# Optimization experiments

Measured on AMD Instinct MI355X. Metric: run time of the kernel, lower is better.

## Reference

```python
import math
import jax, jax.numpy as jnp
from jax import lax


D_MODEL = 1024
BATCH = 2
SEQ = 8192
DEPTH = 4

GRID_W = 64
CTX_LEN = 256
LN_EPS = 1e-5

HEAD_DIM = 64
N_HEADS_A = D_MODEL // (2 * HEAD_DIM)
V_DIM = 2 * HEAD_DIM
QK_W = N_HEADS_A * 2 * HEAD_DIM
V_W = N_HEADS_A * V_DIM
ATTN_OUT = V_W
ATTN_SCALE = HEAD_DIM ** -0.5
Q_BLOCK = 128
ROPE_BASE = 10000.0
ROPE_AXIS_PAIRS = HEAD_DIM // 4

CHUNK = 128
SGU_GROUPS = 4
SGU_W = D_MODEL // 2
SGU_GC = SGU_W // SGU_GROUPS

AB_IN = 2 * QK_W + V_W + 2 * SGU_W
AB_OUT = ATTN_OUT + SGU_W
AB_SPLITS = [QK_W, 2 * QK_W, 2 * QK_W + V_W, 2 * QK_W + V_W + SGU_W]

POOL_WINDOWS = (2, 4, 8, 16)
N_POOL_GROUPS = len(POOL_WINDOWS)
POOL_W = D_MODEL
POOL_GC = POOL_W // N_POOL_GROUPS

P_HEADS = 8
N_KEYS = 128
N_EXPERTS = N_KEYS * N_KEYS
P_TOPK = 16
D_KEY = 256
D_KEY_HALF = D_KEY // 2
PEER_BLOCK = 128


def layer_norm(h, g, b):
    h32 = h.astype(jnp.float32)
    mu = jnp.mean(h32, axis=-1, keepdims=True)
    var = jnp.mean(jnp.square(h32 - mu), axis=-1, keepdims=True)
    out = (h32 - mu) * lax.rsqrt(var + LN_EPS) * g.astype(jnp.float32) + b.astype(jnp.float32)
    return out.astype(h.dtype)


def modulate(h, shift, scale):
    return h * (1.0 + scale) + shift


def axial_rope_tables(rows):
    row = jnp.repeat(jnp.arange(rows, dtype=jnp.float32), GRID_W)
    col = jnp.tile(jnp.arange(GRID_W, dtype=jnp.float32), rows)
    inv = ROPE_BASE ** (-jnp.arange(ROPE_AXIS_PAIRS, dtype=jnp.float32) / ROPE_AXIS_PAIRS)
    ang = jnp.concatenate([row[:, None] * inv, col[:, None] * inv], axis=-1)
    return jnp.cos(ang), jnp.sin(ang)


def apply_rope(t, cos, sin):
    t32 = t.astype(jnp.float32)
    half = HEAD_DIM // 2
    a, b = t32[..., :half], t32[..., half:]
    cs = cos[None, :, None, None, :]
    sn = sin[None, :, None, None, :]
    return jnp.concatenate([a * cs - b * sn, a * sn + b * cs], axis=-1).astype(t.dtype)


def diff_attn_block(q, k, v, lam):
    s = jnp.einsum('bqhmd,bkhmd->bhmqk', q, k).astype(jnp.float32) * ATTN_SCALE
    p = jax.nn.softmax(s, axis=-1)
    a = (p[:, :, 0] - lam * p[:, :, 1]).astype(v.dtype)
    return jnp.einsum('bhqk,bkhe->bqhe', a, v)


def head_rms(o, g, lam_init):
    o32 = o.astype(jnp.float32)
    o32 = o32 * lax.rsqrt(jnp.mean(o32 * o32, axis=-1, keepdims=True) + LN_EPS)
    return (o32 * g.astype(jnp.float32) * (1.0 - lam_init)).astype(o.dtype)


def spatial_gate(gu, gv, ln_g, ln_b, w_s, b_s):
    u = jax.nn.gelu(gu)
    v = layer_norm(jax.nn.gelu(gv), ln_g, ln_b)
    bsz, t, _ = v.shape
    v = v.reshape(bsz, t // CHUNK, CHUNK, SGU_GROUPS, SGU_GC)
    s = jnp.einsum('gpq,bnqgc->bnpgc', w_s, v) + b_s.T[:, :, None]
    return u * s.reshape(bsz, t, SGU_W)


def mixer_ab(hx, hc, w_in, w_out, lam_vec, norm_g, sgu_ln_g, sgu_ln_b, sgu_w, sgu_b,
             lam_init, cos, sin, ctx_out):
    bsz, s_len, _ = hx.shape
    c_len = hc.shape[1]
    lq1, lk1, lq2, lk2 = lam_vec.astype(jnp.float32)
    lam = jnp.exp(jnp.sum(lq1 * lk1)) - jnp.exp(jnp.sum(lq2 * lk2)) + lam_init
    q_x, k_x, v_x, gu_x, gv_x = jnp.split(hx @ w_in, AB_SPLITS, axis=-1)
    q_x = apply_rope(q_x.reshape(bsz, s_len, N_HEADS_A, 2, HEAD_DIM), cos, sin)
    k_x = apply_rope(k_x.reshape(bsz, s_len, N_HEADS_A, 2, HEAD_DIM), cos, sin)
    v_x = v_x.reshape(bsz, s_len, N_HEADS_A, V_DIM)
    if ctx_out:
        q_c, k_c, v_c, gu_c, gv_c = jnp.split(hc @ w_in, AB_SPLITS, axis=-1)
    else:
        k_c, v_c = jnp.split(hc @ w_in[:, QK_W:2 * QK_W + V_W], [QK_W], axis=-1)
    k_c = k_c.reshape(bsz, c_len, N_HEADS_A, 2, HEAD_DIM)
    v_c = v_c.reshape(bsz, c_len, N_HEADS_A, V_DIM)
    k_all = jnp.concatenate([k_c, k_x], axis=1)
    v_all = jnp.concatenate([v_c, v_x], axis=1)
    n_blk = s_len // Q_BLOCK
    qb = jnp.moveaxis(q_x.reshape(bsz, n_blk, Q_BLOCK, N_HEADS_A, 2, HEAD_DIM), 1, 0)
    o_x = lax.map(lambda qblk: diff_attn_block(qblk, k_all, v_all, lam), qb)
    o_x = jnp.moveaxis(o_x, 0, 1).reshape(bsz, s_len, N_HEADS_A, V_DIM)
    a_x = head_rms(o_x, norm_g, lam_init).reshape(bsz, s_len, ATTN_OUT)
    g_x = spatial_gate(gu_x, gv_x, sgu_ln_g, sgu_ln_b, sgu_w, sgu_b)
    y_x = jnp.concatenate([a_x, g_x], axis=-1) @ w_out
    if not ctx_out:
        return y_x, None
    q_c = q_c.reshape(bsz, c_len, N_HEADS_A, 2, HEAD_DIM)
    o_c = diff_attn_block(q_c, k_c, v_c, lam)
    a_c = head_rms(o_c, norm_g, lam_init).reshape(bsz, c_len, ATTN_OUT)
    g_c = spatial_gate(gu_c, gv_c, sgu_ln_g, sgu_ln_b, sgu_w, sgu_b)
    y_c = jnp.concatenate([a_c, g_c], axis=-1) @ w_out
    return y_x, y_c


def multiscale_pool(h):
    bsz, t, _ = h.shape
    h32 = h.astype(jnp.float32)
    cs = jnp.concatenate([jnp.zeros((bsz, 1, POOL_W), jnp.float32), jnp.cumsum(h32, axis=1)], axis=1)
    pos = jnp.arange(t)
    outs = []
    for g, w in enumerate(POOL_WINDOWS):
        lo = jnp.clip(pos - w // 2, 0, t)
        hi = jnp.clip(pos + (w - w // 2), 0, t)
        seg = cs[:, :, g * POOL_GC:(g + 1) * POOL_GC]
        cnt = (hi - lo).astype(jnp.float32)[None, :, None]
        outs.append((seg[:, hi] - seg[:, lo]) / cnt)
    pooled = jnp.concatenate(outs, axis=-1)
    return (pooled - h32).astype(h.dtype)


def mixer_pool(h, w_in, w_grp, scale, w_out):
    m = multiscale_pool(h @ w_in)
    bsz, t, _ = m.shape
    m = jnp.einsum('btgc,gce->btge', m.reshape(bsz, t, N_POOL_GROUPS, POOL_GC), w_grp)
    return (m.reshape(bsz, t, POOL_W) * scale) @ w_out


def peer(h, wq, keys, u_tab, v_tab):
    n, d = h.shape
    hb = h.reshape(n // PEER_BLOCK, PEER_BLOCK, d)

    def block(hblk):
        q = (hblk @ wq).reshape(PEER_BLOCK, P_HEADS, 2, D_KEY_HALF)
        s = jnp.einsum('nhpd,hpkd->nhpk', q, keys).astype(jnp.float32)
        top_s, top_i = lax.top_k(s, P_TOPK)
        cand_s = (top_s[:, :, 0, :, None] + top_s[:, :, 1, None, :]).reshape(PEER_BLOCK, P_HEADS, P_TOPK * P_TOPK)
        cand_i = (top_i[:, :, 0, :, None] * N_KEYS + top_i[:, :, 1, None, :]).reshape(PEER_BLOCK, P_HEADS, P_TOPK * P_TOPK)
        best_s, best_pos = lax.top_k(cand_s, P_TOPK)
        idx = jnp.take_along_axis(cand_i, best_pos, axis=-1)
        gate = jax.nn.softmax(best_s, axis=-1)
        u = u_tab[idx]
        v = v_tab[idx]
        act = jax.nn.gelu(jnp.einsum('nd,nhkd->nhk', hblk, u))
        return jnp.einsum('nhk,nhkd->nd', (gate * act).astype(v.dtype), v)

    return lax.map(block, hb).reshape(n, d)


def setup_inputs(seed: int = 0) -> dict:
    key = jax.random.key(seed)
    ks = jax.random.split(key, 24)
    n_even = (DEPTH + 1) // 2
    n_odd = DEPTH // 2
    beta = (8.0 * DEPTH) ** -0.25

    def nrm(k, shape, s):
        return jax.random.normal(k, shape, jnp.float32) * s

    return {
        'x': nrm(ks[0], (BATCH, SEQ, D_MODEL), 1.0),
        'c': nrm(ks[1], (BATCH, D_MODEL), 1.0),
        'ctx': nrm(ks[2], (BATCH, CTX_LEN, D_MODEL), 1.0),
        'c_ctx': nrm(ks[3], (D_MODEL,), 1.0),
        'ada_w': nrm(ks[4], (DEPTH, D_MODEL, 6 * D_MODEL), 0.5 * D_MODEL ** -0.5),
        'ada_b': nrm(ks[5], (DEPTH, 6 * D_MODEL), 0.02),
        'ln_g': 1.0 + nrm(ks[6], (DEPTH, 2, D_MODEL), 0.05),
        'ln_b': nrm(ks[7], (DEPTH, 2, D_MODEL), 0.02),
        'ab_w_in': nrm(ks[8], (n_even, D_MODEL, AB_IN), D_MODEL ** -0.5),
        'ab_w_out': nrm(ks[9], (n_even, AB_OUT, D_MODEL), beta * AB_OUT ** -0.5),
        'diff_lam': nrm(ks[10], (n_even, 4, HEAD_DIM), 0.1),
        'diff_norm_g': 1.0 + nrm(ks[11], (n_even, V_DIM), 0.05),
        'sgu_ln_g': 1.0 + nrm(ks[12], (n_even, SGU_W), 0.05),
        'sgu_ln_b': nrm(ks[13], (n_even, SGU_W), 0.02),
        'sgu_w': nrm(ks[14], (n_even, SGU_GROUPS, CHUNK, CHUNK), CHUNK ** -0.5),
        'sgu_b': 1.0 + nrm(ks[15], (n_even, SGU_GROUPS, CHUNK), 0.1),
        'pool_w_in': nrm(ks[16], (n_odd, D_MODEL, POOL_W), D_MODEL ** -0.5),
        'pool_w_grp': nrm(ks[17], (n_odd, N_POOL_GROUPS, POOL_GC, POOL_GC), POOL_GC ** -0.5),
        'pool_scale': 1.0 + nrm(ks[18], (n_odd, POOL_W), 0.1),
        'pool_w_out': nrm(ks[19], (n_odd, POOL_W, D_MODEL), beta * POOL_W ** -0.5),
        'peer_wq': nrm(ks[20], (DEPTH, D_MODEL, P_HEADS * D_KEY), D_MODEL ** -0.5),
        'peer_keys': nrm(ks[21], (DEPTH, P_HEADS, 2, N_KEYS, D_KEY_HALF), D_KEY_HALF ** -0.5),
        'peer_u': nrm(ks[22], (DEPTH, N_EXPERTS, D_MODEL), D_MODEL ** -0.5),
        'peer_v': nrm(ks[23], (DEPTH, N_EXPERTS, D_MODEL), beta),
    }


def reference(x, c, ctx, c_ctx, ada_w, ada_b, ln_g, ln_b, ab_w_in, ab_w_out, diff_lam,
              diff_norm_g, sgu_ln_g, sgu_ln_b, sgu_w, sgu_b, pool_w_in, pool_w_grp,
              pool_scale, pool_w_out, peer_wq, peer_keys, peer_u, peer_v):
    bsz, s_len, d = x.shape
    c_len = ctx.shape[1]
    rows = s_len // GRID_W
    cos, sin = axial_rope_tables(rows)
    alpha = (2.0 * DEPTH) ** 0.25
    last_ctx_read = 2 * ((DEPTH - 1) // 2)
    silu_c = jax.nn.silu(c)
    silu_cc = jax.nn.silu(c_ctx)
    xs, cs = x, ctx
    for i in range(DEPTH):
        j = i // 2
        even = i % 2 == 0
        ctx_out = i < last_ctx_read
        sh1, sc1, g1, sh2, sc2, g2 = jnp.split((silu_c @ ada_w[i] + ada_b[i])[:, None, :], 6, axis=-1)
        hx = modulate(xs, sh1, sc1)
        if ctx_out or even:
            csh1, csc1, cg1, csh2, csc2, cg2 = jnp.split(silu_cc @ ada_w[i] + ada_b[i], 6, axis=-1)
            hc = modulate(cs, csh1, csc1)
        if even:
            lam_init = 0.8 - 0.6 * math.exp(-0.3 * i)
            yx, yc = mixer_ab(hx, hc, ab_w_in[j], ab_w_out[j], diff_lam[j], diff_norm_g[j],
                              sgu_ln_g[j], sgu_ln_b[j], sgu_w[j], sgu_b[j], lam_init, cos, sin, ctx_out)
        else:
            yx = mixer_pool(hx, pool_w_in[j], pool_w_grp[j], pool_scale[j], pool_w_out[j])
            yc = mixer_pool(hc, pool_w_in[j], pool_w_grp[j], pool_scale[j], pool_w_out[j]) if ctx_out else None
        xs = layer_norm(alpha * xs + g1 * yx, ln_g[i, 0], ln_b[i, 0])
        hx = modulate(xs, sh2, sc2)
        if ctx_out:
            cs = layer_norm(alpha * cs + cg1 * yc, ln_g[i, 0], ln_b[i, 0])
            hc = modulate(cs, csh2, csc2)
            f = peer(jnp.concatenate([hc, hx], axis=1).reshape(-1, d),
                     peer_wq[i], peer_keys[i], peer_u[i], peer_v[i]).reshape(bsz, c_len + s_len, d)
            fc, fx = f[:, :c_len], f[:, c_len:]
# ... rest of the reference not shown
```

## Files before the change

kernel.hip:

```cpp
#include <hip/hip_runtime.h>
#include <hip/hip_cooperative_groups.h>
#include <cstdio>
#include <cstdint>
namespace cg = cooperative_groups;

typedef unsigned short bf16_t;
typedef short bf16x8 __attribute__((ext_vector_type(8)));
typedef float f32x4 __attribute__((ext_vector_type(4)));
typedef unsigned u32x4 __attribute__((ext_vector_type(4)));
typedef unsigned u32x2 __attribute__((ext_vector_type(2)));
typedef float f32x2v __attribute__((ext_vector_type(2)));
typedef __bf16 bf16x2_t __attribute__((ext_vector_type(2)));

constexpr int DM = 1024, NBATCH = 2, SEQ = 8192, CTXL = 256, DEPTH = 4;
constexpr int NLAT = NBATCH * SEQ;
constexpr int NCTX = NBATCH * CTXL;
constexpr int NTOK = NLAT + NCTX;
constexpr int LKV = CTXL + SEQ;
constexpr int NH = 8;
constexpr int NEXP = 16384;
constexpr float LN_EPS = 1e-5f;
constexpr float ALPHA = 1.6817928305074290f;
constexpr float QSCALE = 0.125f * 1.4426950408889634f;

constexpr size_t al256(size_t x) { return (x + 255) / 256 * 256; }
constexpr size_t SZ_TAB = (size_t)DEPTH * NEXP * DM;
constexpr size_t SZ_QKV = (size_t)NBATCH * NH * LKV * 128 * 2;
constexpr size_t SZ_XS = (size_t)NTOK * DM * 4;
constexpr size_t OFF_U8 = 0;
constexpr size_t OFF_V8 = OFF_U8 + SZ_TAB;
constexpr size_t OFF_Q = OFF_V8 + SZ_TAB;
constexpr size_t OFF_K = OFF_Q + SZ_QKV;
constexpr size_t OFF_V = OFF_K + SZ_QKV;
constexpr size_t OFF_XSA = OFF_V + SZ_QKV;
constexpr size_t OFF_XSB = OFF_XSA + SZ_XS;
constexpr size_t OFF_Z = OFF_XSB + SZ_XS;
constexpr size_t OFF_H = OFF_Z + SZ_XS;
constexpr size_t OFF_HB = OFF_H + (size_t)NTOK * DM * 2;
constexpr size_t OFF_CAT = OFF_HB + (size_t)NTOK * DM * 2;
constexpr size_t OFF_GU = OFF_CAT + (size_t)NTOK * 1536 * 2;
constexpr size_t OFF_GV = OFF_GU + (size_t)NTOK * 512 * 2;
constexpr size_t OFF_M1 = OFF_GV + (size_t)NTOK * 512 * 2;
constexpr size_t OFF_M2 = OFF_M1 + (size_t)NTOK * DM * 2;
constexpr size_t OFF_SC = OFF_M2 + (size_t)NTOK * DM * 2;
constexpr size_t OFF_IDX = OFF_SC;
constexpr size_t OFF_GATE = OFF_IDX + (size_t)NTOK * 128 * 4;
constexpr size_t OFF_WIN = OFF_GATE + (size_t)NTOK * 128 * 4;
constexpr size_t OFF_WOUT = OFF_WIN + (size_t)2 * 4096 * 1024 * 2;
constexpr size_t OFF_PIN = OFF_WOUT + (size_t)2 * 1024 * 1536 * 2;
constexpr size_t OFF_POUT = OFF_PIN + (size_t)2 * 1024 * 1024 * 2;
constexpr size_t OFF_WQK = OFF_POUT + (size_t)2 * 1024 * 1024 * 2;
constexpr size_t OFF_MOD = OFF_WQK + (size_t)4 * 2048 * 1024 * 2;
constexpr size_t OFF_MODP = OFF_MOD + al256((size_t)4 * 3 * 6144 * 4);
constexpr size_t OFF_ROPE = OFF_MODP + al256((size_t)2 * 4 * 3 * 6144 * 4);
constexpr size_t OFF_LAM = OFF_ROPE + al256((size_t)128 * 16 * 2 * 4);
constexpr size_t OFF_PART = OFF_LAM + 256;
constexpr size_t OFF_PW = OFF_PART + (size_t)NTOK * 8 * 128 * 4;
constexpr size_t OFF_H8 = OFF_PW + (size_t)NTOK * 128 * 4;
constexpr size_t OFF_BAR = OFF_H8 + (size_t)2 * NTOK * DM;
constexpr size_t WS_END = OFF_BAR + 512 + 8192;

struct KArgs {
  const float* in[24];
  float* out;
  char* ws;
};
struct Params {
  const float* const* in;
  float* out;
  char* ws;
};
enum { IN_x, IN_c, IN_ctx, IN_c_ctx, IN_ada_w, IN_ada_b, IN_ln_g, IN_ln_b, IN_ab_w_in, IN_ab_w_out, IN_diff_lam, IN_diff_norm_g, IN_sgu_ln_g, IN_sgu_ln_b,
       IN_sgu_w, IN_sgu_b, IN_pool_w_in, IN_pool_w_grp, IN_pool_scale, IN_pool_w_out, IN_peer_wq, IN_peer_keys, IN_peer_u, IN_peer_v };
#define AS_GLOBAL(T, ptr) ((T)(__attribute__((address_space(1))) char*)(char*)(ptr))
#define PIN(p, name) AS_GLOBAL(const float*, (p).in[IN_##name])

constexpr int LDS_BYTES = 144 * 1024;

__device__ __forceinline__ int make_tid(int swid) {
  int t;
  asm volatile("v_mbcnt_lo_u32_b32 %0, -1, 0\n\tv_mbcnt_hi_u32_b32 %0, -1, %0" : "=v"(t));
  return (swid << 6) | t;
}
__device__ __forceinline__ int lbid() { int b = blockIdx.x; asm volatile("" : "+s"(b)); return b; }
__device__ __forceinline__ bf16_t f2bf(float f) {
  unsigned u = __float_as_uint(f);
  u += 0x7fffu + ((u >> 16) & 1u);
  return (bf16_t)(u >> 16);
}
__device__ __forceinline__ float bf2f(bf16_t b) { return __uint_as_float(((unsigned)b) << 16); }
__device__ __forceinline__ unsigned pk2(float lo, float hi) { return (unsigned)f2bf(lo) | ((unsigned)f2bf(hi) << 16); }
typedef _Float16 f16x8 __attribute__((ext_vector_type(8)));
// ... 553 lines not shown
      u32x2 w = {pk2h(h[0], h[1]), pk2h(h[2], h[3])};
      *(u32x2*)(H + (size_t)row * DM + col) = w;
    }
  }
}

__device__ void phase_ln(const Params& p, const hstream_t* Zin, hstream_t* XSo, int layer, int lnidx, int nrows, bf16_t* Hout, int mlayer, int msh, int nrows_h, bool final, int tid_) {
  const int wid = __builtin_amdgcn_readfirstlane(tid_ >> 6), lane = tid_ & 63;
  const float* g = PIN(p, ln_g) + (size_t)(layer * 2 + lnidx) * DM;
  const float* bt = PIN(p, ln_b) + (size_t)(layer * 2 + lnidx) * DM;
  for (int row = lbid() * 8 + wid; row < nrows; row += gridDim.x * 8) {
    const int who = who_of_row(row);
    f32x4 v[4];
    float s = 0.f;
#pragma unroll
    for (int i = 0; i < 4; ++i) { v[i] = ld4h(Zin + (size_t)row * DM + i * 256 + lane * 4); s += (v[i][0] + v[i][1]) + (v[i][2] + v[i][3]); }
    const float mu = wave_sum(s, lane) * (1.0f / DM);
    float q = 0.f;
#pragma unroll
    for (int i = 0; i < 4; ++i) { const f32x4 d = v[i] - mu; q += (d[0] * d[0] + d[1] * d[1]) + (d[2] * d[2] + d[3] * d[3]); }
    const float rstd = rsqrtf(wave_sum(q, lane) * (1.0f / DM) + LN_EPS);
#pragma unroll
    for (int i = 0; i < 4; ++i) {
      const int col = i * 256 + lane * 4;
      const f32x4 gg = *(const f32x4*)(g + col), bb = *(const f32x4*)(bt + col);
      const f32x4 xo = (v[i] - mu) * rstd * gg + bb;
      if (final) { *(f32x4*)(p.out + (size_t)row * DM + col) = xo; }
      else {
        st4h(XSo + (size_t)row * DM + col, xo);
        if (row < nrows_h) {
          const f32x4 s1 = *(const f32x4*)(mod_ptr(p, mlayer, who, msh) + col), s2 = *(const f32x4*)(mod_ptr(p, mlayer, who, msh + 1) + col);
          const f32x4 h = xo * (s2 + 1.0f) + s1;
          u32x2 w;
          w = (u32x2){pk2h(h[0], h[1]), pk2h(h[2], h[3])};
          *(u32x2*)(Hout + (size_t)row * DM + col) = w;
          if (lnidx == 0) {
            f32x4 h4;
#pragma unroll
            for (int j = 0; j < 4; ++j) h4[j] = fminf(fmaxf(h[j] * 4.0f, -448.0f), 448.0f);
            const unsigned hi = __builtin_amdgcn_cvt_pk_fp8_f32(h4[2], h4[3], __builtin_amdgcn_cvt_pk_fp8_f32(h4[0], h4[1], 0, false), true);
            const f32x2v b0 = __builtin_amdgcn_cvt_pk_f32_fp8((int)hi, false), b1 = __builtin_amdgcn_cvt_pk_f32_fp8((int)hi, true);
            const unsigned lo = __builtin_amdgcn_cvt_pk_fp8_f32(h4[2] - b1[0], h4[3] - b1[1], __builtin_amdgcn_cvt_pk_fp8_f32(h4[0] - b0[0], h4[1] - b0[1], 0, false), true);
            unsigned char* h8 = (unsigned char*)(p.ws + OFF_H8) + (size_t)row * DM + col;
            *(unsigned*)h8 = hi; *(unsigned*)(h8 + (size_t)NTOK * DM) = lo;
          }
        }
      }
    }
  }
}

typedef short s16x4 __attribute__((ext_vector_type(4)));
typedef float f32x16 __attribute__((ext_vector_type(16)));
#define KSWZ(row, colB) ((row) * 256 + ((colB) ^ (((row) & 7) << 4)))
#define SBAR() __builtin_amdgcn_sched_barrier(0)
constexpr float ATT_SCALE = 0.125f, ATT_THR = 8.f;
#ifndef ATT_SDEPTH
#define ATT_SDEPTH 1
#endif
constexpr int SHM_KV = 64 * 128 * 2;
__device__ __forceinline__ int crow(int r, int hi) { return (r & 3) + 8 * (r >> 2) + 4 * hi; }
__device__ __forceinline__ unsigned cvtpk(float lo, float hi) {
  unsigned r; asm volatile("v_cvt_pk_bf16_f32 %0, %1, %2" : "=v"(r) : "v"(lo), "v"(hi)); return r;
}
__device__ __forceinline__ void qkt(f32x16& p0, f32x16& p1, const char* Ks, const bf16x8* qr, int r32, int hi, int m, float negM) {
#pragma unroll
  for (int r = 0; r < 16; ++r) { p0[r] = negM; p1[r] = negM; }
#pragma unroll
  for (int d0 = 0; d0 < 4; ++d0) {
    const int cb = (m * 64 + d0 * 16 + hi * 8) * 2;
    const bf16x8 b0 = *reinterpret_cast<const bf16x8*>(Ks + KSWZ(r32, cb));
    const bf16x8 b1 = *reinterpret_cast<const bf16x8*>(Ks + KSWZ(32 + r32, cb));
    p0 = __builtin_amdgcn_mfma_f32_32x32x16_bf16(b0, qr[d0], p0, 0, 0, 0);
    p1 = __builtin_amdgcn_mfma_f32_32x32x16_bf16(b1, qr[d0], p1, 0, 0, 0);
  }
}
__device__ __forceinline__ int v_st(int k, int c) { const int kk = (k & ~0xC) | ((k & 4) << 1) | ((k & 8) >> 1); return ((kk >> 3) * 4 + (c >> 5)) * 512 + ((kk & 7) * 32 + (c & 31)) * 2; }
__device__ __forceinline__ int v_rd_base(int lane) { return ((lane & 3) << 3) | (((lane >> 2) & 3) << 6) | (((lane >> 4) & 1) << 5) | (((lane >> 5) & 1) << 8); }
// ... 305 lines not shown
    for (int i = 0; i < 8; ++i) S[i] = 0.f;
    {
      const int lo = t0 - h < 0 ? 0 : t0 - h, hi = t0 + h > T ? T : t0 + h;
      for (int q = lo; q < hi; ++q) { float v[8]; ld8h(colp + (size_t)q * 1024, v);
#pragma unroll
        for (int i = 0; i < 8; ++i) S[i] += v[i]; }
    }
    for (int t = t0; t < t0 + 32; ++t) {
      const int lo = t - h < 0 ? 0 : t - h, hi = t + h > T ? T : t + h;
      const float inv = 1.0f / (float)(hi - lo);
      float x[8];
      ld8h(colp + (size_t)t * 1024, x);
      u32x4 w;
#pragma unroll
      for (int i = 0; i < 4; ++i) w[i] = pk2h(S[2 * i] * inv - x[2 * i], S[2 * i + 1] * inv - x[2 * i + 1]);
      *(u32x4*)(M2 + (size_t)(base + t) * 1024 + cg * 8) = w;
      if (t + h < T) { float v[8]; ld8h(colp + (size_t)(t + h) * 1024, v);
#pragma unroll
        for (int i = 0; i < 8; ++i) S[i] += v[i]; }
      if (t - h >= 0) { float v[8]; ld8h(colp + (size_t)(t - h) * 1024, v);
#pragma unroll
        for (int i = 0; i < 8; ++i) S[i] -= v[i]; }
    }
  }
}

__device__ __forceinline__ void fp8x16_to_f32(const u32x4 w, float (&f)[16]) {
#pragma unroll
  for (int q = 0; q < 4; ++q) {
    const f32x2v lo = __builtin_amdgcn_cvt_pk_f32_fp8((int)w[q], false), hi = __builtin_amdgcn_cvt_pk_f32_fp8((int)w[q], true);
    f[4 * q] = lo[0]; f[4 * q + 1] = lo[1]; f[4 * q + 2] = hi[0]; f[4 * q + 3] = hi[1];
  }
}
#define PEER_LOAD_IDS(dst, k) do { const int _t = wv + (k) * nwv; const i32x4* _ip = (const i32x4*)(IDX + ((size_t)g * NTOK + _t) * 16); \
    dst##0 = _ip[0]; dst##1 = _ip[1]; dst##2 = _ip[2]; dst##3 = _ip[3]; } while (0)
#define PEER_GATHER_H0(buf, TAB, id) do { \
    buf[0] = *(const u32x4*)(TAB + (size_t)id##0[0] * 128); buf[1] = *(const u32x4*)(TAB + (size_t)id##0[1] * 128); buf[2] = *(const u32x4*)(TAB + (size_t)id##0[2] * 128); buf[3] = *(const u32x4*)(TAB + (size_t)id##0[3] * 128); \
    buf[4] = *(const u32x4*)(TAB + (size_t)id##1[0] * 128); buf[5] = *(const u32x4*)(TAB + (size_t)id##1[1] * 128); buf[6] = *(const u32x4*)(TAB + (size_t)id##1[2] * 128); buf[7] = *(const u32x4*)(TAB + (size_t)id##1[3] * 128); } while (0)
#define PEER_GATHER_H1(buf, TAB, id) do { \
    buf[0] = *(const u32x4*)(TAB + (size_t)id##2[0] * 128); buf[1] = *(const u32x4*)(TAB + (size_t)id##2[1] * 128); buf[2] = *(const u32x4*)(TAB + (size_t)id##2[2] * 128); buf[3] = *(const u32x4*)(TAB + (size_t)id##2[3] * 128); \
    buf[4] = *(const u32x4*)(TAB + (size_t)id##3[0] * 128); buf[5] = *(const u32x4*)(TAB + (size_t)id##3[1] * 128); buf[6] = *(const u32x4*)(TAB + (size_t)id##3[2] * 128); buf[7] = *(const u32x4*)(TAB + (size_t)id##3[3] * 128); } while (0)

constexpr int PU_WLDS = 16384 + 1024;
__device__ void phase_peer_u(const Params& p, int layer, int nrows, char* shm, int tid_) {
  const int tid = tid_, wid = __builtin_amdgcn_readfirstlane(tid >> 6), lane = tid & 63, bid = lbid();
  const int s = bid & 7, wv = (bid >> 3) * 8 + wid, nwv = (gridDim.x >> 3) * 8;
  const int g = lane >> 3, c = lane & 7;
  const int m16 = lane & 15, kg = lane >> 4;
  const unsigned char* U = (const unsigned char*)(p.ws + OFF_U8) + (size_t)(layer * 8 + s) * NEXP * 128 + c * 16;
  const int* IDX = (const int*)(p.ws + OFF_IDX);
  float* PART = (float*)(p.ws + OFF_PART);
  const int e8 = (kg & 1) * 8;
  const unsigned char* HPa = (const unsigned char*)(p.ws + OFF_H8) + (size_t)(m16 & 1) * NTOK * DM + s * 128 + 32 * kg + e8;
  const unsigned char* HPb = HPa + 8 - 2 * e8;
  const int n = wv < nrows ? (nrows - wv + nwv - 1) / nwv : 0;
  if (n == 0) return;
  char* wl = shm + wid * PU_WLDS;
  const int wa0 = g * 128 + ((c ^ (g >> 1)) << 4), wa1 = (8 + g) * 128 + ((c ^ (4 + (g >> 1))) << 4);
  int ra[4];
#pragma unroll
  for (int j = 0; j < 4; ++j) ra[j] = m16 * 128 + (((2 * kg + (j >> 1)) ^ (m16 >> 1)) << 4) + (((j ^ kg) & 1) << 3);
  i32x4 idc0, idc1, idc2, idc3, idn0, idn1, idn2, idn3;
  u32x4 bufA[8], bufB[8];
  long hc[4], hn[4];
#define PU_HLOAD(h, k) do { const size_t _o = (size_t)(wv + (k) * nwv) * DM; h[0] = *(const long*)(HPa + _o); h[2] = *(const long*)(HPa + _o + 16); \
    h[1] = *(const long*)(HPb + _o); h[3] = *(const long*)(HPb + _o + 16); } while (0)
#define PU_HALF(buf, hb, ab) do { \
    _Pragma("unroll") for (int i = 0; i < 8; ++i) *(u32x4*)(wl + (hb) + (i >> 1) * 2048 + ((i & 1) ? wa1 : wa0)) = buf[i]; \
    asm volatile("" ::: "memory"); \
    _Pragma("unroll") for (int j = 0; j < 4; ++j) { \
      _Pragma("unroll") for (int q = 0; q < 4; ++q) { \
        const long a = *(const long*)(wl + (hb) + q * 2048 + ra[j]); \
        acc[(ab) + q] = __builtin_amdgcn_mfma_f32_16x16x32_fp8_fp8(a, hc[j], acc[(ab) + q], 0, 0, 0); } } } while (0)
  PEER_LOAD_IDS(idc, 0);
  PEER_GATHER_H0(bufA, U, idc); PU_HLOAD(hc, 0);
  if (n > 1) PEER_LOAD_IDS(idn, 1);
  for (int k = 0; k < n; ++k) {
    PEER_GATHER_H1(bufB, U, idc);
    __builtin_amdgcn_sched_barrier(0);
    f32x4 acc[8];
#pragma unroll
    for (int q = 0; q < 8; ++q) acc[q] = (f32x4){0.f, 0.f, 0.f, 0.f};
    PU_HALF(bufA, 0, 0);
    __builtin_amdgcn_sched_barrier(0);
    if (k + 1 < n) { PEER_GATHER_H0(bufA, U, idn); PU_HLOAD(hn, k + 1); }
    idc0 = idn0; idc1 = idn1; idc2 = idn2; idc3 = idn3;
    if (k + 2 < n) PEER_LOAD_IDS(idn, k + 2);
    __builtin_amdgcn_sched_barrier(0);
    PU_HALF(bufB, 8192, 4);
    if (m16 < 2) {
#pragma unroll
      for (int q = 0; q < 8; ++q) *(f32x4*)(wl + 16384 + m16 * 512 + (q * 16 + 4 * kg) * 4) = acc[q];
    }
    asm volatile("" ::: "memory");
    const f32x2v o0 = *(const f32x2v*)(wl + 16384 + lane * 8), o1 = *(const f32x2v*)(wl + 16384 + 512 + lane * 8);
    *(f32x2v*)(PART + ((size_t)(wv + k * nwv) * 8 + s) * 128 + lane * 2) = o0 + o1;
#pragma unroll
    for (int j = 0; j < 4; ++j) hc[j] = hn[j];
    __builtin_amdgcn_sched_barrier(0);
  }
#undef PU_HLOAD
#undef PU_HALF
}
__device__ void phase_peer_w(const Params& p, int nrows, int tid_) {
  const int wid = __builtin_amdgcn_readfirstlane(tid_ >> 6), lane = tid_ & 63;
  const float* PART = (const float*)(p.ws + OFF_PART);
  const float* GATE = (const float*)(p.ws + OFF_GATE);
  float* W = (float*)(p.ws + OFF_PW);
  for (int t = lbid() * 8 + wid; t < nrows; t += gridDim.x * 8) {
    f32x2v acc2 = {0.f, 0.f};
#pragma unroll
    for (int q = 0; q < 8; ++q) acc2 += *(const f32x2v*)(PART + ((size_t)t * 8 + q) * 128 + lane * 2);
    const int G = lane >> 3, m0 = 2 * (lane & 7), g0 = m0 & 7, ii = 2 * G + (m0 >> 3);
    const float gt0 = GATE[((size_t)g0 * NTOK + t) * 16 + ii], gt1 = GATE[((size_t)(g0 + 1) * NTOK + t) * 16 + ii];
    W[(size_t)t * 128 + g0 * 16 + ii] = gt0 * gelu_tanh(acc2[0] * (1.0f / 256.0f));
    W[(size_t)t * 128 + (g0 + 1) * 16 + ii] = gt1 * gelu_tanh(acc2[1] * (1.0f / 256.0f));
  }
}
__device__ void phase_peer_v(const Params& p, int layer, const hstream_t* XSin, hstream_t* Zout, int nrows, int tid_) {
  const int tid = tid_, wid = __builtin_amdgcn_readfirstlane(tid >> 6), lane = tid & 63, bid = lbid();
  const int s = bid & 7, wv = (bid >> 3) * 8 + wid, nwv = (gridDim.x >> 3) * 8;
  const int g = lane >> 3, c = lane & 7;
  const bool b5 = (lane & 32) != 0, b4 = (lane & 16) != 0, b3 = (lane & 8) != 0;
  const unsigned char* Vt = (const unsigned char*)(p.ws + OFF_V8) + (size_t)(layer * 8 + s) * NEXP * 128 + c * 16;
  const int* IDX = (const int*)(p.ws + OFF_IDX);
  const float* W = (const float*)(p.ws + OFF_PW);
  const int col = s * 128 + c * 16 + g * 2;
  const int n = wv < nrows ? (nrows - wv + nwv - 1) / nwv : 0;
  if (n == 0) return;
  i32x4 idc0, idc1, idc2, idc3, idn0, idn1, idn2, idn3;
  u32x4 bufA[8], bufB[8];
  f32x2v wc2, wn2, xc2, xn2;
#define PV_MLOAD(w2, x2, k) do { const int _t = wv + (k) * nwv; w2 = *(const f32x2v*)(W + (size_t)_t * 128 + lane * 2); { const unsigned _xw = *(const unsigned*)(XSin + (size_t)_t * DM + col); x2 = (f32x2v){hlo(_xw), hhi(_xw)}; } } while (0)
#define PV_HALF(buf, base) do { \
    _Pragma("unroll") for (int i = 0; i < 8; ++i) { \
      const float w = shl_f((i & 1) ? wc2[1] : wc2[0], (lane & 56) + (((base) + i) >> 1)); \
      float f[16]; fp8x16_to_f32(buf[i], f); \
      _Pragma("unroll") for (int j = 0; j < 16; ++j) o[j] = fmaf(w, f[j], o[j]); } } while (0)
  PEER_LOAD_IDS(idc, 0);
  PEER_GATHER_H0(bufA, Vt, idc); PV_MLOAD(wc2, xc2, 0);
  if (n > 1) PEER_LOAD_IDS(idn, 1);
  for (int k = 0; k < n; ++k) {
    PEER_GATHER_H1(bufB, Vt, idc);
    __builtin_amdgcn_sched_barrier(0);
    float o[16];
#pragma unroll
    for (int j = 0; j < 16; ++j) o[j] = 0.f;
    PV_HALF(bufA, 0);
    __builtin_amdgcn_sched_barrier(0);
    if (k + 1 < n) { PEER_GATHER_H0(bufA, Vt, idn); PV_MLOAD(wn2, xn2, k + 1); }
    idc0 = idn0; idc1 = idn1; idc2 = idn2; idc3 = idn3;
    if (k + 2 < n) PEER_LOAD_IDS(idn, k + 2);
    __builtin_amdgcn_sched_barrier(0);
    PV_HALF(bufB, 8);
    float r8[8], r4[4], r2[2];
#pragma unroll
    for (int i = 0; i < 8; ++i) { const float keep = b5 ? o[8 + i] : o[i], send = b5 ? o[i] : o[8 + i]; r8[i] = keep + shx_f(send, 32, lane); }
#pragma unroll
    for (int i = 0; i < 4; ++i) { const float keep = b4 ? r8[4 + i] : r8[i], send = b4 ? r8[i] : r8[4 + i]; r4[i] = keep + shx_f(send, 16, lane); }
#pragma unroll
    for (int i = 0; i < 2; ++i) { const float keep = b3 ? r4[2 + i] : r4[i], send = b3 ? r4[i] : r4[2 + i]; r2[i] = keep + shx_f(send, 8, lane); }
    const int t = wv + k * nwv;
    const f32x2v g2 = *(const f32x2v*)(mod_ptr(p, layer, who_of_row(t), 5) + col);
    *(unsigned*)(Zout + (size_t)t * DM + col) = pk2h(ALPHA * xc2[0] + g2[0] * r2[0] * 0.125f, ALPHA * xc2[1] + g2[1] * r2[1] * 0.125f);
    wc2 = wn2; xc2 = xn2;
    __builtin_amdgcn_sched_barrier(0);
  }
#undef PV_MLOAD
#undef PV_HALF
}

constexpr int NSTEP = 9;
constexpr int NPHASE = 2 + NSTEP * DEPTH;

__device__ void run_phase(const Params& pin, int ph, char* shm, int tid_) {
  Params p = pin;
  { unsigned zoff = 0; asm volatile("" : "+s"(zoff));
    p.ws = pin.ws + zoff; }
  if (ph == 0) { phase_prologue_a(p, shm, tid_); return; }
  if (ph == 1) { phase_prologue_b(p, tid_); return; }
  const int layer = (ph - 2) / NSTEP, step = (ph - 2) % NSTEP;
  const bool even = (layer & 1) == 0;
  const int jl = layer >> 1;
  const bool ctx_out = layer < 2;
  const int nrows = ctx_out ? NTOK : NLAT;
  const int mt_upd = nrows / 256;
  hstream_t* XSA = (hstream_t*)(p.ws + OFF_XSA);
  hstream_t* XSB = (hstream_t*)(p.ws + OFF_XSB);
  hstream_t* Z = (hstream_t*)(p.ws + OFF_Z);
  const bf16_t* H = (const bf16_t*)(p.ws + OFF_H);
  const float* modl = (const float*)(p.ws + OFF_MOD) + (size_t)layer * 3 * 6144;
  if (step == 0) {
    if (even) {
      EpiInProj e{(bf16_t*)(p.ws + OFF_Q), (bf16_t*)(p.ws + OFF_K), (bf16_t*)(p.ws + OFF_V), (bf16_t*)(p.ws + OFF_GU), (bf16_t*)(p.ws + OFF_GV),
                  (const float*)(p.ws + OFF_ROPE), (unsigned*)(p.ws + OFF_BAR + 256) + jl * 32};
      const int mt = (layer <= 2) ? NTOK / 256 : NLAT / 256;
      gemm_phase<true>(H, (const bf16_t*)(p.ws + OFF_WIN) + (size_t)jl * 4096 * 1024, NLAT / 256, (mt * 256) - NLAT, 16, 1024, e, shm, tid_);
    } else {
      EpiBf16Store e{(bf16_t*)(p.ws + OFF_M1), 1024};
      gemm_phase<true>(H, (const bf16_t*)(p.ws + OFF_PIN) + (size_t)jl * 1024 * 1024, NLAT / 256, nrows - NLAT, 4, 1024, e, shm, tid_);
    }
  } else if (step == 1) {
    if (even) phase_mixer_fast(p, layer, shm, tid_);
    else phase_pool(p, nrows, tid_);
  } else if (step == 2) {
    EpiResid e{XSA, Z, modl, 2};
    if (even) gemm_phase<true>((const bf16_t*)(p.ws + OFF_CAT), (const bf16_t*)(p.ws + OFF_WOUT) + (size_t)jl * 1024 * 1536, NLAT / 256, nrows - NLAT, 4, 1536, e, shm, tid_);
    else gemm_phase<true>((const bf16_t*)(p.ws + OFF_M2), (const bf16_t*)(p.ws + OFF_POUT) + (size_t)jl * 1024 * 1024, NLAT / 256, nrows - NLAT, 4, 1024, e, shm, tid_);
  } else if (step == 3) {
    phase_ln(p, Z, XSB, layer, 0, nrows, (bf16_t*)(p.ws + OFF_HB), layer, 3, nrows, false, tid_);
  } else if (step == 4) {
    EpiTopK e{(int*)(p.ws + OFF_IDX), (float*)(p.ws + OFF_GATE)};
    gemm_phase<true>((const bf16_t*)(p.ws + OFF_HB), (const bf16_t*)(p.ws + OFF_WQK) + (size_t)layer * 2048 * 1024, NLAT / 256, nrows - NLAT, 8, 1024, e, shm, tid_);
  } else if (step == 5) {
    phase_peer_u(p, layer, nrows, shm, tid_);
  } else if (step == 6) {
    phase_peer_w(p, nrows, tid_);
  } else if (step == 7) {
    phase_peer_v(p, layer, XSB, Z, nrows, tid_);
  } else {
    const int nl = layer + 1;
    const int nrows_next = (nl <= 2) ? NTOK : NLAT;
    phase_ln(p, Z, XSA, layer, 1, nrows, (bf16_t*)(p.ws + OFF_H), nl, 0, nrows_next < nrows ? nrows_next : nrows, layer == DEPTH - 1, tid_);
  }
}

#define XB_XCNT(j) (64 * (j))
#define XB_XSUB(j) (512 + 64 * (j))
#define XB_XGEN(j) (1024 + 64 * (j))
#define XB_TOP 1536
#define XB_TOPGEN 1600
#define XB_WORDS 1664
__device__ __forceinline__ unsigned xb_ld(unsigned* p) { return __hip_atomic_load(p, __ATOMIC_RELAXED, __HIP_MEMORY_SCOPE_AGENT); }
__device__ __forceinline__ unsigned xb_add(unsigned* p, unsigned v) { return __hip_atomic_fetch_add(p, v, __ATOMIC_RELAXED, __HIP_MEMORY_SCOPE_AGENT); }
__device__ __forceinline__ void grid_barrier(unsigned* bar, int xcc, unsigned nloc, unsigned nx, int tid_) {
  asm volatile("s_waitcnt vmcnt(0) lgkmcnt(0)" ::: "memory");
  __syncthreads();
  if (tid_ == 0) {
    const unsigned old = xb_add(&bar[XB_XSUB(xcc)], 1u);
    const unsigned gen = old / nloc;
    if (old + 1u == (gen + 1u) * nloc) {
      __builtin_amdgcn_fence(__ATOMIC_RELEASE, "agent");
      asm volatile("s_waitcnt vmcnt(0)" ::: "memory");
      const unsigned og = xb_add(&bar[XB_TOP], 1u);
      const unsigned tg = og / nx;
      if (og + 1u == (tg + 1u) * nx) xb_add(&bar[XB_TOPGEN], 1u);
      else while (xb_ld(&bar[XB_TOPGEN]) == tg) __builtin_amdgcn_s_sleep(1);
      __builtin_amdgcn_fence(__ATOMIC_ACQUIRE, "agent");
// ... 81 lines not shown
```

Baseline: 5.756 ms.

## Replace fp8 MFMA PEER up-projection with packed-FMA dot products on bf16 hidden

Removes the hi/lo fp8 split of the modulated hidden state from the layer-norm epilogue, along with its workspace buffer. The PEER up-projection now computes per-expert dot products with packed fp32 FMAs against the bf16 hidden row instead of fp8 MFMA through LDS staging, and reduces the partial sums with cross-lane shuffles. The down-projection is reworked the same way with packed FMAs, the index prefetch is split into two halves, and the gelu scale moves from the weight phase into the up-projection. This cuts the fp8 conversion and the extra hidden-state writes and reads, and frees LDS, at the cost of more VALU work in place of matrix-core work.

```diff
diff --git a/kernel.hip b/kernel.hip
--- a/kernel.hip
+++ b/kernel.hip
@@ -56,8 +56,7 @@
 constexpr size_t OFF_LAM = OFF_ROPE + al256((size_t)128 * 16 * 2 * 4);
 constexpr size_t OFF_PART = OFF_LAM + 256;
 constexpr size_t OFF_PW = OFF_PART + (size_t)NTOK * 8 * 128 * 4;
-constexpr size_t OFF_H8 = OFF_PW + (size_t)NTOK * 128 * 4;
-constexpr size_t OFF_BAR = OFF_H8 + (size_t)2 * NTOK * DM;
+constexpr size_t OFF_BAR = OFF_PW + (size_t)NTOK * 128 * 4;
 constexpr size_t WS_END = OFF_BAR + 512 + 8192;
 
 struct KArgs {
@@ -677,18 +676,9 @@
           const f32x4 s1 = *(const f32x4*)(mod_ptr(p, mlayer, who, msh) + col), s2 = *(const f32x4*)(mod_ptr(p, mlayer, who, msh + 1) + col);
           const f32x4 h = xo * (s2 + 1.0f) + s1;
           u32x2 w;
-          w = (u32x2){pk2h(h[0], h[1]), pk2h(h[2], h[3])};
+          if (lnidx == 0) w = (u32x2){pk2h(h[0], h[1]), pk2h(h[2], h[3])};
+          else w = (u32x2){pk2h(h[0], h[1]), pk2h(h[2], h[3])};
           *(u32x2*)(Hout + (size_t)row * DM + col) = w;
-          if (lnidx == 0) {
-            f32x4 h4;
-#pragma unroll
-            for (int j = 0; j < 4; ++j) h4[j] = fminf(fmaxf(h[j] * 4.0f, -448.0f), 448.0f);
-            const unsigned hi = __builtin_amdgcn_cvt_pk_fp8_f32(h4[2], h4[3], __builtin_amdgcn_cvt_pk_fp8_f32(h4[0], h4[1], 0, false), true);
-            const f32x2v b0 = __builtin_amdgcn_cvt_pk_f32_fp8((int)hi, false), b1 = __builtin_amdgcn_cvt_pk_f32_fp8((int)hi, true);
-            const unsigned lo = __builtin_amdgcn_cvt_pk_fp8_f32(h4[2] - b1[0], h4[3] - b1[1], __builtin_amdgcn_cvt_pk_fp8_f32(h4[0] - b0[0], h4[1] - b0[1], 0, false), true);
-            unsigned char* h8 = (unsigned char*)(p.ws + OFF_H8) + (size_t)row * DM + col;
-            *(unsigned*)h8 = hi; *(unsigned*)(h8 + (size_t)NTOK * DM) = lo;
-          }
         }
       }
     }
@@ -1060,74 +1050,69 @@
     f[4 * q] = lo[0]; f[4 * q + 1] = lo[1]; f[4 * q + 2] = hi[0]; f[4 * q + 3] = hi[1];
   }
 }
-#define PEER_LOAD_IDS(dst, k) do { const int _t = wv + (k) * nwv; const i32x4* _ip = (const i32x4*)(IDX + ((size_t)g * NTOK + _t) * 16); \
-    dst##0 = _ip[0]; dst##1 = _ip[1]; dst##2 = _ip[2]; dst##3 = _ip[3]; } while (0)
+#define PEER_LOAD_IDS_LO(dst, k) do { const int _t = wv + (k) * nwv; const i32x4* _ip = (const i32x4*)(IDX + ((size_t)g * NTOK + _t) * 16); dst##0 = _ip[0]; dst##1 = _ip[1]; } while (0)
+#define PEER_LOAD_IDS_HI(dst, k) do { const int _t = wv + (k) * nwv; const i32x4* _ip = (const i32x4*)(IDX + ((size_t)g * NTOK + _t) * 16); dst##2 = _ip[2]; dst##3 = _ip[3]; } while (0)
+#define PEER_ROW(TAB, id) (*(const u32x4*)((TAB) + (unsigned)(((id) << 7) | c16)))
 #define PEER_GATHER_H0(buf, TAB, id) do { \
-    buf[0] = *(const u32x4*)(TAB + (size_t)id##0[0] * 128); buf[1] = *(const u32x4*)(TAB + (size_t)id##0[1] * 128); buf[2] = *(const u32x4*)(TAB + (size_t)id##0[2] * 128); buf[3] = *(const u32x4*)(TAB + (size_t)id##0[3] * 128); \
-    buf[4] = *(const u32x4*)(TAB + (size_t)id##1[0] * 128); buf[5] = *(const u32x4*)(TAB + (size_t)id##1[1] * 128); buf[6] = *(const u32x4*)(TAB + (size_t)id##1[2] * 128); buf[7] = *(const u32x4*)(TAB + (size_t)id##1[3] * 128); } while (0)
+    buf[0] = PEER_ROW(TAB, id##0[0]); buf[1] = PEER_ROW(TAB, id##0[1]); buf[2] = PEER_ROW(TAB, id##0[2]); buf[3] = PEER_ROW(TAB, id##0[3]); \
+    buf[4] = PEER_ROW(TAB, id##1[0]); buf[5] = PEER_ROW(TAB, id##1[1]); buf[6] = PEER_ROW(TAB, id##1[2]); buf[7] = PEER_ROW(TAB, id##1[3]); } while (0)
 #define PEER_GATHER_H1(buf, TAB, id) do { \
-    buf[0] = *(const u32x4*)(TAB + (size_t)id##2[0] * 128); buf[1] = *(const u32x4*)(TAB + (size_t)id##2[1] * 128); buf[2] = *(const u32x4*)(TAB + (size_t)id##2[2] * 128); buf[3] = *(const u32x4*)(TAB + (size_t)id##2[3] * 128); \
-    buf[4] = *(const u32x4*)(TAB + (size_t)id##3[0] * 128); buf[5] = *(const u32x4*)(TAB + (size_t)id##3[1] * 128); buf[6] = *(const u32x4*)(TAB + (size_t)id##3[2] * 128); buf[7] = *(const u32x4*)(TAB + (size_t)id##3[3] * 128); } while (0)
-
-constexpr int PU_WLDS = 16384 + 1024;
-__device__ void phase_peer_u(const Params& p, int layer, int nrows, char* shm, int tid_) {
+    buf[0] = PEER_ROW(TAB, id##2[0]); buf[1] = PEER_ROW(TAB, id##2[1]); buf[2] = PEER_ROW(TAB, id##2[2]); buf[3] = PEER_ROW(TAB, id##2[3]); \
+    buf[4] = PEER_ROW(TAB, id##3[0]); buf[5] = PEER_ROW(TAB, id##3[1]); buf[6] = PEER_ROW(TAB, id##3[2]); buf[7] = PEER_ROW(TAB, id##3[3]); } while (0)
+
+__device__ void phase_peer_u(const Params& p, int layer, int nrows, int tid_) {
   const int tid = tid_, wid = __builtin_amdgcn_readfirstlane(tid >> 6), lane = tid & 63, bid = lbid();
   const int s = bid & 7, wv = (bid >> 3) * 8 + wid, nwv = (gridDim.x >> 3) * 8;
-  const int g = lane >> 3, c = lane & 7;
-  const int m16 = lane & 15, kg = lane >> 4;
-  const unsigned char* U = (const unsigned char*)(p.ws + OFF_U8) + (size_t)(layer * 8 + s) * NEXP * 128 + c * 16;
+  const int g = lane >> 3, c = lane & 7, c16 = c * 16;
+  const bool b2 = (lane & 4) != 0, b1 = (lane & 2) != 0, b0 = (lane & 1) != 0;
+  const bf16_t* H = (const bf16_t*)(p.ws + OFF_HB) + s * 128 + c * 16;
+  const unsigned char* U = (const unsigned char*)(p.ws + OFF_U8) + (size_t)(layer * 8 + s) * NEXP * 128;
   const int* IDX = (const int*)(p.ws + OFF_IDX);
   float* PART = (float*)(p.ws + OFF_PART);
-  const int e8 = (kg & 1) * 8;
-  const unsigned char* HPa = (const unsigned char*)(p.ws + OFF_H8) + (size_t)(m16 & 1) * NTOK * DM + s * 128 + 32 * kg + e8;
-  const unsigned char* HPb = HPa + 8 - 2 * e8;
   const int n = wv < nrows ? (nrows - wv + nwv - 1) / nwv : 0;
   if (n == 0) return;
-  char* wl = shm + wid * PU_WLDS;
-  const int wa0 = g * 128 + ((c ^ (g >> 1)) << 4), wa1 = (8 + g) * 128 + ((c ^ (4 + (g >> 1))) << 4);
-  int ra[4];
-#pragma unroll
-  for (int j = 0; j < 4; ++j) ra[j] = m16 * 128 + (((2 * kg + (j >> 1)) ^ (m16 >> 1)) << 4) + (((j ^ kg) & 1) << 3);
-  i32x4 idc0, idc1, idc2, idc3, idn0, idn1, idn2, idn3;
-  u32x4 bufA[8], bufB[8];
-  long hc[4], hn[4];
-#define PU_HLOAD(h, k) do { const size_t _o = (size_t)(wv + (k) * nwv) * DM; h[0] = *(const long*)(HPa + _o); h[2] = *(const long*)(HPa + _o + 16); \
-    h[1] = *(const long*)(HPb + _o); h[3] = *(const long*)(HPb + _o + 16); } while (0)
-#define PU_HALF(buf, hb, ab) do { \
-    _Pragma("unroll") for (int i = 0; i < 8; ++i) *(u32x4*)(wl + (hb) + (i >> 1) * 2048 + ((i & 1) ? wa1 : wa0)) = buf[i]; \
-    asm volatile("" ::: "memory"); \
-    _Pragma("unroll") for (int j = 0; j < 4; ++j) { \
+  i32x4 id0, id1, id2, id3;
+  u32x4 bufA[8], bufB[8], hn0, hn1;
+  f32x2v h2[8];
+#define PU_HLOAD(h0, h1, k) do { const int _t = wv + (k) * nwv; h0 = *(const u32x4*)(H + (size_t)_t * DM); h1 = *(const u32x4*)(H + (size_t)_t * DM + 8); } while (0)
+#define PU_HCVT() do { _Pragma("unroll") for (int q = 0; q < 4; ++q) { h2[q] = (f32x2v){hlo(hn0[q]), hhi(hn0[q])}; h2[4 + q] = (f32x2v){hlo(hn1[q]), hhi(hn1[q])}; } } while (0)
+#define PU_HALF(buf, base) do { \
+    _Pragma("unroll") for (int i = 0; i < 8; ++i) { f32x2v a2 = {0.f, 0.f}; \
       _Pragma("unroll") for (int q = 0; q < 4; ++q) { \
-        const long a = *(const long*)(wl + (hb) + q * 2048 + ra[j]); \
-        acc[(ab) + q] = __builtin_amdgcn_mfma_f32_16x16x32_fp8_fp8(a, hc[j], acc[(ab) + q], 0, 0, 0); } } } while (0)
-  PEER_LOAD_IDS(idc, 0);
-  PEER_GATHER_H0(bufA, U, idc); PU_HLOAD(hc, 0);
-  if (n > 1) PEER_LOAD_IDS(idn, 1);
+        a2 = __builtin_elementwise_fma(h2[2 * q], __builtin_amdgcn_cvt_pk_f32_fp8((int)buf[i][q], false), a2); \
+        a2 = __builtin_elementwise_fma(h2[2 * q + 1], __builtin_amdgcn_cvt_pk_f32_fp8((int)buf[i][q], true), a2); } \
+      pd[(base) + i] = a2[0] + a2[1]; } } while (0)
+  PEER_LOAD_IDS_LO(id, 0); PEER_LOAD_IDS_HI(id, 0);
+  PEER_GATHER_H0(bufA, U, id); PU_HLOAD(hn0, hn1, 0);
+  { const int k1 = n > 1 ? 1 : 0; PEER_LOAD_IDS_LO(id, k1); }
+  PU_HCVT();
   for (int k = 0; k < n; ++k) {
-    PEER_GATHER_H1(bufB, U, idc);
+    const int k1 = k + 1 < n ? k + 1 : k, k2 = k + 2 < n ? k + 2 : n - 1;
+    PEER_GATHER_H1(bufB, U, id);
     __builtin_amdgcn_sched_barrier(0);
-    f32x4 acc[8];
-#pragma unroll
-    for (int q = 0; q < 8; ++q) acc[q] = (f32x4){0.f, 0.f, 0.f, 0.f};
-    PU_HALF(bufA, 0, 0);
+    PEER_LOAD_IDS_HI(id, k1);
     __builtin_amdgcn_sched_barrier(0);
-    if (k + 1 < n) { PEER_GATHER_H0(bufA, U, idn); PU_HLOAD(hn, k + 1); }
-    idc0 = idn0; idc1 = idn1; idc2 = idn2; idc3 = idn3;
-    if (k + 2 < n) PEER_LOAD_IDS(idn, k + 2);
+    float pd[16];
+    PU_HALF(bufA, 0);
     __builtin_amdgcn_sched_barrier(0);
-    PU_HALF(bufB, 8192, 4);
-    if (m16 < 2) {
-#pragma unroll
-      for (int q = 0; q < 8; ++q) *(f32x4*)(wl + 16384 + m16 * 512 + (q * 16 + 4 * kg) * 4) = acc[q];
-    }
-    asm volatile("" ::: "memory");
-    const f32x2v o0 = *(const f32x2v*)(wl + 16384 + lane * 8), o1 = *(const f32x2v*)(wl + 16384 + 512 + lane * 8);
-    *(f32x2v*)(PART + ((size_t)(wv + k * nwv) * 8 + s) * 128 + lane * 2) = o0 + o1;
-#pragma unroll
-    for (int j = 0; j < 4; ++j) hc[j] = hn[j];
+    PEER_GATHER_H0(bufA, U, id); PU_HLOAD(hn0, hn1, k1);
     __builtin_amdgcn_sched_barrier(0);
+    PEER_LOAD_IDS_LO(id, k2);
+    __builtin_amdgcn_sched_barrier(0);
+    PU_HALF(bufB, 8);
+    float r8[8], r4[4], r2[2];
+#pragma unroll
+    for (int i = 0; i < 8; ++i) { const float keep = b2 ? pd[8 + i] : pd[i], send = b2 ? pd[i] : pd[8 + i]; r8[i] = keep + shx_f(send, 4, lane); }
+#pragma unroll
+    for (int i = 0; i < 4; ++i) { const float keep = b1 ? r8[4 + i] : r8[i], send = b1 ? r8[i] : r8[4 + i]; r4[i] = keep + shx_f(send, 2, lane); }
+#pragma unroll
+    for (int i = 0; i < 2; ++i) { const float keep = b0 ? r4[2 + i] : r4[i], send = b0 ? r4[i] : r4[2 + i]; r2[i] = keep + shx_f(send, 1, lane); }
+    *(f32x2v*)(PART + ((size_t)(wv + k * nwv) * 8 + s) * 128 + lane * 2) = (f32x2v){r2[0] * (1.0f / 64.0f), r2[1] * (1.0f / 64.0f)};
+    PU_HCVT();
+    __builtin_amdgcn_sched_barrier(0);
   }
 #undef PU_HLOAD
+#undef PU_HCVT
 #undef PU_HALF
 }
 __device__ void phase_peer_w(const Params& p, int nrows, int tid_) {
@@ -1139,62 +1124,67 @@
     f32x2v acc2 = {0.f, 0.f};
 #pragma unroll
     for (int q = 0; q < 8; ++q) acc2 += *(const f32x2v*)(PART + ((size_t)t * 8 + q) * 128 + lane * 2);
-    const int G = lane >> 3, m0 = 2 * (lane & 7), g0 = m0 & 7, ii = 2 * G + (m0 >> 3);
-    const float gt0 = GATE[((size_t)g0 * NTOK + t) * 16 + ii], gt1 = GATE[((size_t)(g0 + 1) * NTOK + t) * 16 + ii];
-    W[(size_t)t * 128 + g0 * 16 + ii] = gt0 * gelu_tanh(acc2[0] * (1.0f / 256.0f));
-    W[(size_t)t * 128 + (g0 + 1) * 16 + ii] = gt1 * gelu_tanh(acc2[1] * (1.0f / 256.0f));
+    const f32x2v gt = *(const f32x2v*)(GATE + ((size_t)(lane >> 3) * NTOK + t) * 16 + (lane & 7) * 2);
+    *(f32x2v*)(W + (size_t)t * 128 + lane * 2) = (f32x2v){gt[0] * gelu_tanh(acc2[0]), gt[1] * gelu_tanh(acc2[1])};
   }
 }
 __device__ void phase_peer_v(const Params& p, int layer, const hstream_t* XSin, hstream_t* Zout, int nrows, int tid_) {
   const int tid = tid_, wid = __builtin_amdgcn_readfirstlane(tid >> 6), lane = tid & 63, bid = lbid();
   const int s = bid & 7, wv = (bid >> 3) * 8 + wid, nwv = (gridDim.x >> 3) * 8;
-  const int g = lane >> 3, c = lane & 7;
+  const int g = lane >> 3, c = lane & 7, c16 = c * 16;
   const bool b5 = (lane & 32) != 0, b4 = (lane & 16) != 0, b3 = (lane & 8) != 0;
-  const unsigned char* Vt = (const unsigned char*)(p.ws + OFF_V8) + (size_t)(layer * 8 + s) * NEXP * 128 + c * 16;
+  const unsigned char* Vt = (const unsigned char*)(p.ws + OFF_V8) + (size_t)(layer * 8 + s) * NEXP * 128;
   const int* IDX = (const int*)(p.ws + OFF_IDX);
   const float* W = (const float*)(p.ws + OFF_PW);
   const int col = s * 128 + c * 16 + g * 2;
   const int n = wv < nrows ? (nrows - wv + nwv - 1) / nwv : 0;
   if (n == 0) return;
-  i32x4 idc0, idc1, idc2, idc3, idn0, idn1, idn2, idn3;
+  i32x4 id0, id1, id2, id3;
   u32x4 bufA[8], bufB[8];
-  f32x2v wc2, wn2, xc2, xn2;
-#define PV_MLOAD(w2, x2, k) do { const int _t = wv + (k) * nwv; w2 = *(const f32x2v*)(W + (size_t)_t * 128 + lane * 2); { const unsigned _xw = *(const unsigned*)(XSin + (size_t)_t * DM + col); x2 = (f32x2v){hlo(_xw), hhi(_xw)}; } } while (0)
+  f32x2v wc2, wn2;
+  unsigned xw;
 #define PV_HALF(buf, base) do { \
     _Pragma("unroll") for (int i = 0; i < 8; ++i) { \
       const float w = shl_f((i & 1) ? wc2[1] : wc2[0], (lane & 56) + (((base) + i) >> 1)); \
-      float f[16]; fp8x16_to_f32(buf[i], f); \
-      _Pragma("unroll") for (int j = 0; j < 16; ++j) o[j] = fmaf(w, f[j], o[j]); } } while (0)
-  PEER_LOAD_IDS(idc, 0);
-  PEER_GATHER_H0(bufA, Vt, idc); PV_MLOAD(wc2, xc2, 0);
-  if (n > 1) PEER_LOAD_IDS(idn, 1);
+      const f32x2v w2 = {w, w}; \
+      _Pragma("unroll") for (int q = 0; q < 4; ++q) { \
+        o2[2 * q] = __builtin_elementwise_fma(w2, __builtin_amdgcn_cvt_pk_f32_fp8((int)buf[i][q], false), o2[2 * q]); \
+        o2[2 * q + 1] = __builtin_elementwise_fma(w2, __builtin_amdgcn_cvt_pk_f32_fp8((int)buf[i][q], true), o2[2 * q + 1]); } } } while (0)
+  PEER_LOAD_IDS_LO(id, 0); PEER_LOAD_IDS_HI(id, 0);
+  PEER_GATHER_H0(bufA, Vt, id);
+  wc2 = *(const f32x2v*)(W + (size_t)wv * 128 + lane * 2);
+  { const int k1 = n > 1 ? 1 : 0; PEER_LOAD_IDS_LO(id, k1); }
   for (int k = 0; k < n; ++k) {
-    PEER_GATHER_H1(bufB, Vt, idc);
+    const int k1 = k + 1 < n ? k + 1 : k, k2 = k + 2 < n ? k + 2 : n - 1;
+    const int t = wv + k * nwv;
+    PEER_GATHER_H1(bufB, Vt, id);
     __builtin_amdgcn_sched_barrier(0);
-    float o[16];
-#pragma unroll
-    for (int j = 0; j < 16; ++j) o[j] = 0.f;
+    PEER_LOAD_IDS_HI(id, k1);
+    xw = *(const unsigned*)(XSin + (size_t)t * DM + col);
+    __builtin_amdgcn_sched_barrier(0);
+    f32x2v o2[8];
+#pragma unroll
+    for (int j = 0; j < 8; ++j) o2[j] = (f32x2v){0.f, 0.f};
     PV_HALF(bufA, 0);
     __builtin_amdgcn_sched_barrier(0);
-    if (k + 1 < n) { PEER_GATHER_H0(bufA, Vt, idn); PV_MLOAD(wn2, xn2, k + 1); }
-    idc0 = idn0; idc1 = idn1; idc2 = idn2; idc3 = idn3;
-    if (k + 2 < n) PEER_LOAD_IDS(idn, k + 2);
+    PEER_GATHER_H0(bufA, Vt, id);
+    wn2 = *(const f32x2v*)(W + (size_t)(wv + k1 * nwv) * 128 + lane * 2);
+    __builtin_amdgcn_sched_barrier(0);
+    PEER_LOAD_IDS_LO(id, k2);
     __builtin_amdgcn_sched_barrier(0);
     PV_HALF(bufB, 8);
     float r8[8], r4[4], r2[2];
 #pragma unroll
-    for (int i = 0; i < 8; ++i) { const float keep = b5 ? o[8 + i] : o[i], send = b5 ? o[i] : o[8 + i]; r8[i] = keep + shx_f(send, 32, lane); }
+    for (int i = 0; i < 8; ++i) { const float lo_ = o2[i >> 1][i & 1], hi_ = o2[4 + (i >> 1)][i & 1]; const float keep = b5 ? hi_ : lo_, send = b5 ? lo_ : hi_; r8[i] = keep + shx_f(send, 32, lane); }
 #pragma unroll
     for (int i = 0; i < 4; ++i) { const float keep = b4 ? r8[4 + i] : r8[i], send = b4 ? r8[i] : r8[4 + i]; r4[i] = keep + shx_f(send, 16, lane); }
 #pragma unroll
     for (int i = 0; i < 2; ++i) { const float keep = b3 ? r4[2 + i] : r4[i], send = b3 ? r4[i] : r4[2 + i]; r2[i] = keep + shx_f(send, 8, lane); }
-    const int t = wv + k * nwv;
     const f32x2v g2 = *(const f32x2v*)(mod_ptr(p, layer, who_of_row(t), 5) + col);
-    *(unsigned*)(Zout + (size_t)t * DM + col) = pk2h(ALPHA * xc2[0] + g2[0] * r2[0] * 0.125f, ALPHA * xc2[1] + g2[1] * r2[1] * 0.125f);
-    wc2 = wn2; xc2 = xn2;
+    *(unsigned*)(Zout + (size_t)t * DM + col) = pk2h(ALPHA * hlo(xw) + g2[0] * r2[0] * 0.125f, ALPHA * hhi(xw) + g2[1] * r2[1] * 0.125f);
+    wc2 = wn2;
     __builtin_amdgcn_sched_barrier(0);
   }
-#undef PV_MLOAD
 #undef PV_HALF
 }
 
@@ -1241,7 +1231,7 @@
     EpiTopK e{(int*)(p.ws + OFF_IDX), (float*)(p.ws + OFF_GATE)};
     gemm_phase<true>((const bf16_t*)(p.ws + OFF_HB), (const bf16_t*)(p.ws + OFF_WQK) + (size_t)layer * 2048 * 1024, NLAT / 256, nrows - NLAT, 8, 1024, e, shm, tid_);
   } else if (step == 5) {
-    phase_peer_u(p, layer, nrows, shm, tid_);
+    phase_peer_u(p, layer, nrows, tid_);
   } else if (step == 6) {
     phase_peer_w(p, nrows, tid_);
   } else if (step == 7) {
```

Measured after the change: 5.579 ms. 1.03x faster.
